# Performance work log

Hardware: AMD Instinct MI355X
Metric: run time of the kernel (lower is better)

The kernel has to match this reference:

```python
"""Hybrid bidirectional encoder layer (1 layer) with parallel head groups.

Inputs:
  x         (BATCH, SEQ, D_MODEL)   residual stream
  norm_w    (D_MODEL,)              pre-RMSNorm gain
  w_in      (D_MODEL, 4*CONV_WIDTH + 4*ATTN_WIDTH)  single combined input projection
  conv_w    (CONV_K, CONV_WIDTH)    depthwise centred width-3 convolution
  conv_b    (CONV_WIDTH,)           convolution bias
  q_norm_w  (HEAD_DIM,)             per-head query RMS gain (QK-norm)
  k_norm_w  (HEAD_DIM,)             per-head key RMS gain (QK-norm)
  rel_bias  (NUM_BUCKETS, ATTN_HEADS)  T5 relative-position bias table (shared by all layers)
  w_out     (MIX_WIDTH, D_MODEL)    single output projection over concatenated head groups
Output:
  (BATCH, SEQ, D_MODEL)
"""
import math
import jax, jax.numpy as jnp
from jax import lax

D_MODEL = 1024
BATCH = 2
SEQ = 16384
DEPTH = 1

MIX_WIDTH = D_MODEL
CONV_WIDTH = MIX_WIDTH // 2
ATTN_HEADS = 8
HEAD_DIM = (MIX_WIDTH - CONV_WIDTH) // ATTN_HEADS
ATTN_WIDTH = ATTN_HEADS * HEAD_DIM
CONV_K = 3
DILATED_CONFIGS = ((128, 1), (512, 4), (2048, 16))
Q_BLOCK = 128
NUM_BUCKETS = 32
MAX_DISTANCE = 1024
EPS = 1e-6
NEG = -1e30


def rmsnorm(x, w):
    xf = x.astype(jnp.float32)
    y = xf * lax.rsqrt(jnp.mean(xf * xf, axis=-1, keepdims=True) + EPS)
    return (y * w.astype(jnp.float32)).astype(x.dtype)


def t5_bucket(rel):
    """Bidirectional T5 bucket of rel = key_pos - query_pos (tokens), int32 -> int32 in [0, NUM_BUCKETS)."""
    half_b = NUM_BUCKETS // 2
    max_exact = half_b // 2
    ret = jnp.where(rel > 0, half_b, 0)
    n = jnp.abs(rel)
    nf = jnp.maximum(n, 1).astype(jnp.float32)
    large = max_exact + (jnp.log(nf / max_exact) / math.log(MAX_DISTANCE / max_exact)
                         * (half_b - max_exact)).astype(jnp.int32)
    large = jnp.minimum(large, half_b - 1)
    return ret + jnp.where(n < max_exact, n, large)


def dilated_window_attention(q, k, v, rel_bias, window, dilation):
    """Centred dilated sliding-window attention for one (window, dilation) pair.

    q, k, v: (b, s, nh, dh) (already QK-normed). Each query at i attends to i + dilation*j,
    j in [-window/(2*dilation), window/(2*dilation)]. Keys are gathered by stride: the
    sequence is split into `dilation` residue classes, each a contiguous sequence on which
    the pattern becomes a band of half-width `half`, swept in Q_BLOCK-query banded blocks.
    Returns output (b, s, nh, dh) float32 and log-sum-exp of the logits (b, s, nh).
    """
    b, s, nh, dh = q.shape
    half = window // (2 * dilation)
    length = s // dilation
    n_blk = -(-length // Q_BLOCK)
    padded = n_blk * Q_BLOCK
    kb_len = Q_BLOCK + 2 * half
    bd = b * dilation

    def to_residue(t):
        t = t.reshape(b, length, dilation, nh, dh)
        return t.transpose(0, 2, 3, 1, 4).reshape(bd, nh, length, dh)

    qr = jnp.pad(to_residue(q), ((0, 0), (0, 0), (0, padded - length), (0, 0)))
    qr = qr.reshape(bd, nh, n_blk, Q_BLOCK, dh)
    pad_kv = ((0, 0), (0, 0), (half, padded - length + half), (0, 0))
    kr = jnp.pad(to_residue(k), pad_kv)
    vr = jnp.pad(to_residue(v), pad_kv)

    key_idx = jnp.arange(n_blk)[:, None] * Q_BLOCK + jnp.arange(kb_len)[None, :]
    kblk = kr[:, :, key_idx]
    vblk = vr[:, :, key_idx]

    logits = jnp.einsum('bhnqd,bhnkd->bhnqk', qr, kblk,
                        preferred_element_type=jnp.float32) * (dh ** -0.5)

    rel = jnp.arange(kb_len)[None, :] - half - jnp.arange(Q_BLOCK)[:, None]
    band = jnp.abs(rel) <= half
    buckets = t5_bucket(jnp.clip(rel, -half, half) * dilation)
    bias = rel_bias[buckets].astype(jnp.float32).transpose(2, 0, 1)
    key_pos = key_idx - half
    key_ok = (key_pos >= 0) & (key_pos < length)
    mask = band[None, :, :] & key_ok[:, None, :]
    logits = jnp.where(mask[None, None], logits + bias[None, :, None], NEG)

    m = jnp.max(logits, axis=-1, keepdims=True)
    p = jnp.exp(logits - m)
    denom = jnp.sum(p, axis=-1, keepdims=True)
    o = jnp.einsum('bhnqk,bhnkd->bhnqd', p, vblk.astype(jnp.float32)) / denom
    lse = (m + jnp.log(denom))[..., 0]

    o = o.reshape(bd, nh, padded, dh)[:, :, :length]
    o = o.reshape(b, dilation, nh, length, dh).transpose(0, 3, 1, 2, 4).reshape(b, s, nh, dh)
    lse = lse.reshape(bd, nh, padded)[:, :, :length]
    lse = lse.reshape(b, dilation, nh, length).transpose(0, 3, 1, 2).reshape(b, s, nh)
    return o, lse


def short_gated_conv(u, gate_b, gate_c, conv_w, conv_b):
    """y = B * conv_w3(C * u), depthwise centred width-3 convolution. u: (b, s, CONV_WIDTH)."""
    pad = (CONV_K - 1) // 2
    z = lax.conv_general_dilated(gate_c * u, conv_w[:, None, :].astype(u.dtype),
                                 window_strides=(1,), padding=((pad, pad),),
                                 dimension_numbers=('NWC', 'WIO', 'NWC'),
                                 feature_group_count=CONV_WIDTH)
    return gate_b * (z + conv_b.astype(u.dtype))


def setup_inputs(seed: int = 0) -> dict:
    key = jax.random.key(seed)
    ks = jax.random.split(key, 9)
    proj_cols = 4 * CONV_WIDTH + 4 * ATTN_WIDTH
    x = jax.random.normal(ks[0], (BATCH, SEQ, D_MODEL), jnp.float32)
    norm_w = 1.0 + 0.05 * jax.random.normal(ks[1], (D_MODEL,), jnp.float32)
    w_in = jax.random.normal(ks[2], (D_MODEL, proj_cols), jnp.float32) * D_MODEL ** -0.5
    conv_w = jax.random.normal(ks[3], (CONV_K, CONV_WIDTH), jnp.float32) * CONV_K ** -0.5
    conv_b = 0.01 * jax.random.normal(ks[4], (CONV_WIDTH,), jnp.float32)
    q_norm_w = 1.0 + 0.05 * jax.random.normal(ks[5], (HEAD_DIM,), jnp.float32)
    k_norm_w = 1.0 + 0.05 * jax.random.normal(ks[6], (HEAD_DIM,), jnp.float32)
    rel_bias = 0.5 * jax.random.normal(ks[7], (NUM_BUCKETS, ATTN_HEADS), jnp.float32)
    w_out = jax.random.normal(ks[8], (MIX_WIDTH, D_MODEL), jnp.float32) * MIX_WIDTH ** -0.5
    return {"x": x, "norm_w": norm_w, "w_in": w_in, "conv_w": conv_w, "conv_b": conv_b,
            "q_norm_w": q_norm_w, "k_norm_w": k_norm_w, "rel_bias": rel_bias, "w_out": w_out}


def reference(x, norm_w, w_in, conv_w, conv_b, q_norm_w, k_norm_w, rel_bias, w_out):
    b, s, _ = x.shape
    for _layer in range(DEPTH):
        h = rmsnorm(x, norm_w)
        proj = jnp.einsum('bsd,de->bse', h, w_in)
        c, a = CONV_WIDTH, ATTN_WIDTH
        splits = [c, 2 * c, 3 * c, 4 * c, 4 * c + a, 4 * c + 2 * a, 4 * c + 3 * a]
        u, g_b, g_c, z_conv, q, k, v, z_attn = jnp.split(proj, splits, axis=-1)

        y_conv = short_gated_conv(u, g_b, g_c, conv_w, conv_b) * jax.nn.silu(z_conv)

        q = rmsnorm(q.reshape(b, s, ATTN_HEADS, HEAD_DIM), q_norm_w)
        k = rmsnorm(k.reshape(b, s, ATTN_HEADS, HEAD_DIM), k_norm_w)
        v = v.reshape(b, s, ATTN_HEADS, HEAD_DIM)
        outs, lses = [], []
        for window, dilation in DILATED_CONFIGS:
            o_i, lse_i = dilated_window_attention(q, k, v, rel_bias, window, dilation)
            outs.append(o_i)
            lses.append(lse_i)
        mix = jax.nn.softmax(jnp.stack(lses, axis=0), axis=0)
        o = jnp.einsum('gbsh,gbshd->bshd', mix, jnp.stack(outs, axis=0))
        y_attn = o.reshape(b, s, ATTN_WIDTH).astype(x.dtype) * jax.nn.silu(z_attn)

        y = jnp.concatenate([y_conv, y_attn], axis=-1)
        x = x + jnp.einsum('bse,ed->bsd', y, w_out)
    return x
```

## Files before the change

kernel.hip:

```cpp
#include <hip/hip_runtime.h>
#include <cstdio>
#include <cstdint>

#ifndef PROBE_PHASE
#define PROBE_PHASE -1
#endif
#ifndef STAGE
#define STAGE 4
#endif

namespace pg8 {
#define PG8_LAS __attribute__((address_space(3)))
typedef unsigned short bf16_t;
typedef short bf16x8 __attribute__((ext_vector_type(8)));
typedef float f32x4 __attribute__((ext_vector_type(4)));
typedef unsigned u32x4 __attribute__((ext_vector_type(4)));
typedef unsigned u32x2 __attribute__((ext_vector_type(2)));
constexpr int BM = 256, BK = 64, HALF = 128, HTB = HALF * BK * 2, STAGE_BYTES = 8 * HTB, NXCD = 8, WGM = 8;

__host__ __device__ __forceinline__ int lds_byte(int r, int c) { const int st = (r >> 4) * 2 + (c >> 5), rr = r & 15, cc = c & 31, ob = rr * 64 + cc * 2; return st * 1024 + (ob ^ (((ob >> 9) & 1) << 5)); }
__host__ __device__ __forceinline__ void stage_rc(int b, int& R, int& C) { const int st = b / 1024, sb = b % 1024, swz = sb ^ (((sb >> 9) & 1) << 5); R = (st >> 1) * 16 + swz / 64; C = (st & 1) * 32 + (swz % 64) / 2; }

struct Unit { int pm, pn; };
struct Gemm { const bf16_t* A; const bf16_t* Bt; int M, N, K; };

struct StaticOrder {
    int nM, nN, nwg, G, c;
    __host__ __device__ void init(int M, int N, int G_, int c_) { nM = M / BM; nN = N / BM; nwg = nM * nN; G = G_; c = c_; }
    __host__ __device__ bool next(int i, Unit& u) const {
        const long L = (long)i * G + c; if (L >= nwg) return false;
        int wgid = (int)L; { const int q = nwg / NXCD, r = nwg % NXCD, xcd = wgid % NXCD, off = wgid / NXCD; wgid = (xcd < r ? xcd * (q + 1) : r * (q + 1) + (xcd - r) * q) + off; }
        const int nig = WGM * nN, gid = wgid / nig, fm = gid * WGM, gsz = (nM - fm) < WGM ? (nM - fm) : WGM;
        u.pm = fm + ((wgid % nig) % gsz); u.pn = (wgid % nig) / gsz; return true;
    }
};

__device__ __forceinline__ unsigned cvt_pk_bf16(float lo, float hi) { unsigned r; asm volatile("v_cvt_pk_bf16_f32 %0, %1, %2" : "=v"(r) : "v"(lo), "v"(hi)); return r; }
__device__ __forceinline__ float silu_f(float z) { return z * __builtin_amdgcn_rcpf(1.f + __builtin_amdgcn_exp2f(-1.4426950408889634f * z)); }

struct EpiProj {
    static constexpr bool PERM = false, AFTER_DRAIN = false;
    bf16_t *Y, *QKVZ; float *SBT, *SBG; PG8_LAS unsigned char* xl;
    __device__ __forceinline__ void operator()(const f32x4 (&acc)[2][2][4][2], const Unit& u, int wr, int wc, int fr, int fq) const {
        const int row0 = u.pm * BM + wr * 64 + fr;
        if (u.pn < 8) {
            const int lane = fr + 16 * fq, chl = 16 * wc + 4 * fq, ch0 = 64 * u.pn + chl;
            PG8_LAS float* X = (PG8_LAS float*)xl;
            const PG8_LAS float* CWl = (const PG8_LAS float*)(xl + 2048);
            f32x4 t[2][4], g[2][4];
#pragma unroll
            for (int ai = 0; ai < 2; ++ai)
#pragma unroll
                for (int m = 0; m < 4; ++m) {
                    const f32x4 uu = acc[ai][0][m][0], gb = acc[ai][0][m][1], gc = acc[ai][1][m][0], z = acc[ai][1][m][1];
                    t[ai][m] = gc * uu;
#pragma unroll
                    for (int i = 0; i < 4; ++i) g[ai][m][i] = gb[i] * silu_f(z[i]);
                }
#pragma unroll
            for (int ai = 0; ai < 2; ++ai) { const int grpi = 2 * ai + wr;
                if (fr == 0) *(PG8_LAS f32x4*)(X + (grpi * 2 + 0) * 64 + chl) = t[ai][0];
                if (fr == 15) *(PG8_LAS f32x4*)(X + (grpi * 2 + 1) * 64 + chl) = t[ai][3]; }
            if (wr == 0 && fr < 2) { *(f32x4*)(SBT + ((size_t)(u.pm * 4 + fr) * 512 + ch0)) = t[0][0]; if (fr == 0) *(f32x4*)(SBG + ((size_t)(u.pm * 2 + 0) * 512 + ch0)) = g[0][0]; }
            if (wr == 1 && fr >= 14) { *(f32x4*)(SBT + ((size_t)(u.pm * 4 + fr - 12) * 512 + ch0)) = t[1][3]; if (fr == 15) *(f32x4*)(SBG + ((size_t)(u.pm * 2 + 1) * 512 + ch0)) = g[1][3]; }
            asm volatile("s_waitcnt lgkmcnt(0)" ::: "memory"); __builtin_amdgcn_s_barrier(); asm volatile("" ::: "memory");
            const f32x4 w0 = *(const PG8_LAS f32x4*)(CWl + ch0), w1 = *(const PG8_LAS f32x4*)(CWl + 512 + ch0), w2 = *(const PG8_LAS f32x4*)(CWl + 1024 + ch0), cb = *(const PG8_LAS f32x4*)(CWl + 1536 + ch0);
            const int lprev = (lane & 48) | ((lane - 1) & 15), lnext = (lane & 48) | ((lane + 1) & 15);
#pragma unroll
            for (int ai = 0; ai < 2; ++ai) { const int grpi = 2 * ai + wr;
                const f32x4 xprev = *(const PG8_LAS f32x4*)(X + (((grpi + 3) & 3) * 2 + 1) * 64 + chl), xnext = *(const PG8_LAS f32x4*)(X + (((grpi + 1) & 3) * 2 + 0) * 64 + chl);
#pragma unroll
                for (int m = 0; m < 4; ++m) {
                    const f32x4 ps = m > 0 ? t[ai][m - 1] : xprev, ns = m < 3 ? t[ai][m + 1] : xnext, tc = t[ai][m];
                    f32x4 tp, tn;
#pragma unroll
                    for (int i = 0; i < 4; ++i) { tp[i] = __shfl(fr == 15 ? ps[i] : tc[i], lprev); tn[i] = __shfl(fr == 0 ? ns[i] : tc[i], lnext); }
                    const f32x4 y = g[ai][m] * (w0 * tp + w1 * tc + w2 * tn + cb);
                    const int rt = 128 * ai + 64 * wr + 16 * m + fr;
                    u32x2 yw; yw.x = cvt_pk_bf16(y[0], y[1]); yw.y = cvt_pk_bf16(y[2], y[3]);
                    if (rt != 0 && rt != 255) *(u32x2*)(Y + (size_t)(u.pm * BM + rt) * 1024 + ch0) = yw;
                }
            }
        } else {
            const int grp = (u.pn - 8) >> 1, head = 4 * ((u.pn - 8) & 1) + wc;
            bf16_t* dst = QKVZ + (size_t)grp * (size_t)(16u << 20);
            const int col0 = head * 64 + 8 * fq;
            f32x4 wv[2][2];
            if (grp < 2) { const PG8_LAS float* w = (const PG8_LAS float*)(xl + 10240) + 64 * grp;
#pragma unroll
                for (int bj = 0; bj < 2; ++bj)
#pragma unroll
                    for (int n = 0; n < 2; ++n) wv[bj][n] = *(const PG8_LAS f32x4*)(w + 32 * bj + 8 * fq + 4 * n); }
            const float sc = grp == 0 ? 0.125f * 1.4426950408889634f : 1.f;
#pragma unroll
            for (int ai = 0; ai < 2; ++ai)
#pragma unroll
                for (int m = 0; m < 4; ++m) {
                    f32x4 v[2][2];
#pragma unroll
                    for (int bj = 0; bj < 2; ++bj)
#pragma unroll
                        for (int n = 0; n < 2; ++n) v[bj][n] = acc[ai][bj][m][n];
                    if (grp < 2) {
                        float ss = 0.f;
#pragma unroll
                        for (int bj = 0; bj < 2; ++bj)
#pragma unroll
                            for (int n = 0; n < 2; ++n) ss += (v[bj][n][0] * v[bj][n][0] + v[bj][n][1] * v[bj][n][1]) + (v[bj][n][2] * v[bj][n][2] + v[bj][n][3] * v[bj][n][3]);
                        ss += __shfl_xor(ss, 16); ss += __shfl_xor(ss, 32);
                        const float rs = __builtin_amdgcn_rsqf(ss * (1.f / 64.f) + 1e-6f) * sc;
#pragma unroll
                        for (int bj = 0; bj < 2; ++bj)
#pragma unroll
                            for (int n = 0; n < 2; ++n) v[bj][n] = v[bj][n] * rs * wv[bj][n];
                    } else if (grp == 3) {
#pragma unroll
                        for (int bj = 0; bj < 2; ++bj)
#pragma unroll
                            for (int n = 0; n < 2; ++n)
#pragma unroll
                                for (int i = 0; i < 4; ++i) v[bj][n][i] = silu_f(v[bj][n][i]);
                    }
                    bf16_t* rowp = dst + (size_t)(row0 + ai * HALF + m * 16) * 512 + col0;
#pragma unroll
                    for (int bj = 0; bj < 2; ++bj) { u32x4 w; w.x = cvt_pk_bf16(v[bj][0][0], v[bj][0][1]); w.y = cvt_pk_bf16(v[bj][0][2], v[bj][0][3]); w.z = cvt_pk_bf16(v[bj][1][0], v[bj][1][1]); w.w = cvt_pk_bf16(v[bj][1][2], v[bj][1][3]);
                        *(u32x4*)(rowp + 32 * bj) = w; }
                }
        }
    }
};
struct EpiRes {
    static constexpr bool PERM = false, AFTER_DRAIN = false;
    const float* X; float* O; int ldc;
    __device__ __forceinline__ void operator()(const f32x4 (&acc)[2][2][4][2], const Unit& u, int wr, int wc, int fr, int fq) const {
        const int row0 = u.pm * BM + wr * 64 + fr, col0 = u.pn * BM + wc * 32 + 4 * fq;
#pragma unroll
        for (int ai = 0; ai < 2; ++ai)
#pragma unroll
            for (int m = 0; m < 4; ++m) { const size_t off = (size_t)(row0 + ai * HALF + m * 16) * ldc + col0;
#pragma unroll
                for (int bj = 0; bj < 2; ++bj)
#pragma unroll
                    for (int n = 0; n < 2; ++n) *(f32x4*)(O + off + bj * HALF + n * 16) = acc[ai][bj][m][n] + *(const f32x4*)(X + off + bj * HALF + n * 16); }
    }
};

template <class Epi, class Sched, bool ALIGN_EPI = false, bool SP2 = false>
__device__ __forceinline__ void gemm_phase(PG8_LAS unsigned char* lds, const Gemm g, const Sched& S, const Epi& E) {
    const int tid = threadIdx.x, wid = __builtin_amdgcn_readfirstlane(tid >> 6), lane = tid & 63, wr = wid >> 2, wc = wid & 3, fr = lane & 15, fq = lane >> 4;
    const int K = g.K, nt = K / BK;
    unsigned voffA[2], voffB[2];
#pragma unroll
    for (int i = 0; i < 2; ++i) { int R, C; stage_rc(tid * 16 + i * 8192, R, C);
        voffA[i] = (unsigned)(R * K + C) * 2u; voffB[i] = (unsigned)(R * K + C) * 2u; }
    const size_t kstep = (size_t)(BK * 2);
    const size_t hstep = (size_t)HALF * K * 2;
    const size_t tstep = 2 * hstep;
    const unsigned ldsw = (unsigned)wid * 1024u;
    const int aoff = lds_byte(wr * 64 + fr, fq * 8), boff = lds_byte(wc * 32 + fr, fq * 8);
#define PG8_SA(b, h) (((b) * 2 + (h)) * HTB)
#define PG8_SB(b, h) ((4 + (b) * 2 + (h)) * HTB)
#define PG8_STAGE(bufoff, gbase, voff) do { _Pragma("unroll") for (int _i = 0; _i < 2; ++_i) \
        __builtin_amdgcn_global_load_lds((const unsigned*)((const char*)(gbase) + (voff)[_i]), (PG8_LAS unsigned*)(lds + (bufoff) + ldsw + _i * 8192), 16, 0, 0); } while (0)
#define PG8_LDA(dst, b, h) do { _Pragma("unroll") for (int m = 0; m < 4; ++m) _Pragma("unroll") for (int k = 0; k < 2; ++k) dst[m][k] = *(const PG8_LAS bf16x8*)(lds + PG8_SA(b, h) + aoff + m * 2048 + k * 1024); } while (0)
#define PG8_LDB(dst, b, h) do { _Pragma("unroll") for (int n = 0; n < 2; ++n) _Pragma("unroll") for (int k = 0; k < 2; ++k) dst[n][k] = *(const PG8_LAS bf16x8*)(lds + PG8_SB(b, h) + boff + n * 2048 + k * 1024); } while (0)
#define PG8_MMA(ai, bj, At, Bt) do { __builtin_amdgcn_s_setprio(1); _Pragma("unroll") for (int m = 0; m < 4; ++m) _Pragma("unroll") for (int n = 0; n < 2; ++n) _Pragma("unroll") for (int k = 0; k < 2; ++k) \
        acc[ai][bj][m][n] = __builtin_amdgcn_mfma_f32_16x16x32_bf16(Bt[n][k], At[m][k], acc[ai][bj][m][n], 0, 0, 0); __builtin_amdgcn_s_setprio(0); } while (0)
#define PG8_WAIT_V(n) asm volatile("s_waitcnt vmcnt(" #n ")" ::: "memory")
#define PG8_WAIT_L(n) asm volatile("s_waitcnt lgkmcnt(" #n ")" ::: "memory")
#define PG8_BAR __builtin_amdgcn_s_barrier()
#define PG8_SCHED __builtin_amdgcn_sched_barrier(0)
    Unit cur, nxt; int ui = 0;
    if (!S.next(0, cur)) return;
    f32x4 acc[2][2][4][2];
#pragma unroll
    for (int a = 0; a < 2; ++a)
#pragma unroll
        for (int b = 0; b < 2; ++b)
#pragma unroll
            for (int m = 0; m < 4; ++m)
#pragma unroll
                for (int n = 0; n < 2; ++n) acc[a][b][m][n] = (f32x4){0.f, 0.f, 0.f, 0.f};
    bf16x8 At[4][2], B0[2][2], B1[2][2];
    const char* cA = (const char*)g.A + (size_t)cur.pm * tstep; const char* cB = (const char*)g.Bt + (size_t)cur.pn * tstep;
    if constexpr (SP2) {
        PG8_STAGE(PG8_SB(0, 0), cB, voffB); PG8_STAGE(PG8_SB(0, 1), cB + hstep, voffB); PG8_STAGE(PG8_SA(0, 0), cA, voffA); PG8_STAGE(PG8_SA(0, 1), cA + hstep, voffA);
        if (wr == 1) PG8_BAR;
        PG8_WAIT_V(2); PG8_BAR;
        PG8_STAGE(PG8_SB(1, 0), cB + kstep, voffB); PG8_STAGE(PG8_SA(1, 0), cA + kstep, voffA); PG8_STAGE(PG8_SB(1, 1), cB + hstep + kstep, voffB);
        PG8_WAIT_V(6); PG8_BAR;
    } else {
        PG8_STAGE(PG8_SB(0, 0), cB, voffB); PG8_STAGE(PG8_SA(0, 0), cA, voffA); PG8_STAGE(PG8_SB(0, 1), cB + hstep, voffB); PG8_STAGE(PG8_SA(0, 1), cA + hstep, voffA);
        if (wr == 1) PG8_BAR;
        PG8_WAIT_V(4); PG8_BAR;
        PG8_STAGE(PG8_SB(1, 0), cB + kstep, voffB); PG8_STAGE(PG8_SA(1, 0), cA + kstep, voffA); PG8_STAGE(PG8_SB(1, 1), cB + hstep + kstep, voffB);
        PG8_WAIT_V(6); PG8_BAR;
    }
    for (;;) {
        const bool has_next = S.next(ui + 1, nxt);
        const char* nA = has_next ? (const char*)g.A + (size_t)nxt.pm * tstep : cA; const char* nB = has_next ? (const char*)g.Bt + (size_t)nxt.pn * tstep : cB;
        for (int t = 0; t < nt; t += 2) {
            const bool last = (t == nt - 2);
            const char* a1 = cA + (size_t)(t + 1) * kstep;
            const char* a2 = last ? nA : cA + (size_t)(t + 2) * kstep; const char* b2 = last ? nB : cB + (size_t)(t + 2) * kstep;
            const char* a3 = a2 + kstep; const char* b3 = b2 + kstep;
            if constexpr (SP2) {
            PG8_LDB(B0, 0, 0); PG8_LDB(B1, 0, 1); PG8_SCHED; PG8_LDA(At, 0, 0); PG8_STAGE(PG8_SA(1, 1), a1 + hstep, voffA);
            PG8_WAIT_V(8); PG8_WAIT_L(0); PG8_BAR; PG8_MMA(0, 0, At, B0); PG8_MMA(0, 1, At, B1); PG8_BAR; PG8_SCHED;
            PG8_LDA(At, 0, 1); PG8_STAGE(PG8_SB(0, 0), b2, voffB); PG8_STAGE(PG8_SB(0, 1), b2 + hstep, voffB); PG8_STAGE(PG8_SA(0, 0), a2, voffA);
            PG8_WAIT_V(8); PG8_WAIT_L(0); PG8_BAR; PG8_MMA(1, 0, At, B0); PG8_MMA(1, 1, At, B1); PG8_BAR; PG8_SCHED;
            PG8_LDB(B0, 1, 0); PG8_LDB(B1, 1, 1); PG8_SCHED; PG8_LDA(At, 1, 0); PG8_STAGE(PG8_SA(0, 1), a2 + hstep, voffA);
            PG8_WAIT_V(8); PG8_WAIT_L(0); PG8_BAR; PG8_MMA(0, 0, At, B0); PG8_MMA(0, 1, At, B1); PG8_BAR; PG8_SCHED;
            PG8_LDA(At, 1, 1); PG8_STAGE(PG8_SB(1, 0), b3, voffB); PG8_STAGE(PG8_SB(1, 1), b3 + hstep, voffB); PG8_STAGE(PG8_SA(1, 0), a3, voffA);
            PG8_WAIT_V(8); PG8_WAIT_L(0); PG8_BAR; PG8_MMA(1, 0, At, B0); PG8_MMA(1, 1, At, B1); PG8_BAR; PG8_SCHED;
            } else {
            PG8_LDB(B0, 0, 0); PG8_SCHED; PG8_LDA(At, 0, 0); PG8_STAGE(PG8_SA(1, 1), a1 + hstep, voffA);
            PG8_WAIT_L(8); PG8_BAR; PG8_WAIT_L(0); PG8_MMA(0, 0, At, B0); PG8_BAR; PG8_SCHED;
            PG8_LDB(B1, 0, 1); PG8_STAGE(PG8_SB(0, 0), b2, voffB);
            PG8_BAR; PG8_WAIT_L(0); PG8_MMA(0, 1, At, B1); PG8_BAR;
            PG8_LDA(At, 0, 1); PG8_STAGE(PG8_SA(0, 0), a2, voffA);
            PG8_BAR; PG8_WAIT_L(0); PG8_MMA(1, 0, At, B0); PG8_BAR; PG8_SCHED;
            PG8_STAGE(PG8_SB(0, 1), b2 + hstep, voffB);
            PG8_WAIT_V(6); PG8_BAR; PG8_MMA(1, 1, At, B1); PG8_BAR;
            PG8_LDB(B0, 1, 0); PG8_SCHED; PG8_LDA(At, 1, 0); PG8_STAGE(PG8_SA(0, 1), a2 + hstep, voffA);
            PG8_WAIT_L(8); PG8_BAR; PG8_WAIT_L(0); PG8_MMA(0, 0, At, B0); PG8_BAR; PG8_SCHED;
            PG8_LDB(B1, 1, 1); PG8_STAGE(PG8_SB(1, 0), b3, voffB);
            PG8_BAR; PG8_WAIT_L(0); PG8_MMA(0, 1, At, B1); PG8_BAR;
            PG8_LDA(At, 1, 1); PG8_STAGE(PG8_SA(1, 0), a3, voffA);
            PG8_BAR; PG8_WAIT_L(0); PG8_MMA(1, 0, At, B0); PG8_BAR; PG8_SCHED;
            PG8_STAGE(PG8_SB(1, 1), b3 + hstep, voffB);
            PG8_WAIT_V(6); PG8_BAR; PG8_MMA(1, 1, At, B1); PG8_BAR;
            }
        }
        if constexpr (ALIGN_EPI) { if (wr == 0) PG8_BAR; }
        E(acc, cur, wr, wc, fr, fq);
        if (!has_next) break;
#pragma unroll
        for (int a = 0; a < 2; ++a)
#pragma unroll
            for (int b = 0; b < 2; ++b)
#pragma unroll
                for (int m = 0; m < 4; ++m)
#pragma unroll
                    for (int n = 0; n < 2; ++n) acc[a][b][m][n] = (f32x4){0.f, 0.f, 0.f, 0.f};
        cur = nxt; cA = nA; cB = nB; ++ui;
        if constexpr (ALIGN_EPI) { if (wr == 1) PG8_BAR; }
    }
    PG8_WAIT_V(0);
    if constexpr (!ALIGN_EPI) { if (wr == 0) PG8_BAR; }
    PG8_BAR;
#undef PG8_SA
#undef PG8_SB
#undef PG8_STAGE
#undef PG8_LDA
#undef PG8_LDB
#undef PG8_MMA
#undef PG8_WAIT_V
#undef PG8_WAIT_L
#undef PG8_BAR
#undef PG8_SCHED
}
}

constexpr int D_MODEL = 1024, BATCH = 2, SEQ = 16384, M = BATCH * SEQ, NPROJ = 4096, AW = 512, NHEAD = 8;
constexpr int NWAVES = 8;
constexpr size_t MiB = 1u << 20;
constexpr size_t WS_CTL = 0, CTL_ZERO_BYTES = 1 * MiB;
constexpr size_t WS_TBG = 1 * MiB;
constexpr size_t WS_WIN = 2 * MiB;
constexpr size_t WS_WOUT = 10 * MiB;
constexpr size_t WS_LP4 = 12 * MiB, WS_LP16 = 13 * MiB;
constexpr size_t WS_XN = 16 * MiB;
constexpr size_t WS_SBT = 80 * MiB, WS_SBG = 82 * MiB;
constexpr size_t WS_Q = 144 * MiB, WS_K = 176 * MiB, WS_V = 208 * MiB, WS_ZG = 240 * MiB;
constexpr size_t WS_OP4 = 272 * MiB, WS_OP16 = 304 * MiB;
constexpr size_t WS_Y = 336 * MiB;
constexpr size_t WS_END = 400 * MiB;
constexpr int CW_BAR = 4096;

constexpr int RING_OFF = 0, RING_BYTES = 131072;
constexpr int LDSCTL_OFF = 146432, MISC_OFF = LDSCTL_OFF + 320;
constexpr int LDS_BYTES = 147456;
constexpr int XL_OFF = 131072;
static_assert(XL_OFF + 10752 <= LDSCTL_OFF, "LDS map");

#define GAS __attribute__((address_space(1)))
#define LAS __attribute__((address_space(3)))
typedef unsigned short bf16;
typedef unsigned v4u __attribute__((ext_vector_type(4)));
typedef float f32x4 __attribute__((ext_vector_type(4)));
typedef float f32x16 __attribute__((ext_vector_type(16)));
typedef short bf16x8 __attribute__((ext_vector_type(8)));
typedef short s16x4 __attribute__((ext_vector_type(4)));
typedef GAS unsigned gu32;
#define RLX_AGENT __ATOMIC_RELAXED, __HIP_MEMORY_SCOPE_AGENT
#define LDS_WAIT() asm volatile("s_waitcnt lgkmcnt(0)" ::: "memory")
__device__ __forceinline__ unsigned f2bf(float f) { unsigned u = __builtin_bit_cast(unsigned, f); return (u + 0x7fffu + ((u >> 16) & 1u)) >> 16; }
__device__ __forceinline__ unsigned pk2(float lo, float hi) { return f2bf(lo) | (f2bf(hi) << 16); }
__device__ __forceinline__ float bf2f(unsigned short b) { return __builtin_bit_cast(float, (unsigned)b << 16); }
__device__ __forceinline__ float bflo(unsigned w) { return __builtin_bit_cast(float, w << 16); }
__device__ __forceinline__ float bfhi(unsigned w) { return __builtin_bit_cast(float, w & 0xffff0000u); }

#define XB_TMO      128
#define XB_XCNT(j)  (256  + 64 * (j))
#define XB_XSUB(j)  (1280 + 64 * (j))
#define XB_XGEN(j)  (2304 + 64 * (j))
#define XB_TOP      3328
#define XB_TOPGEN   3392
#define XCD_BAR_WORDS 3456
#define XB_SPIN_CAP (1u << 18)
__device__ __forceinline__ unsigned xb_ld(unsigned* p)              { return __hip_atomic_load(p, __ATOMIC_RELAXED, __HIP_MEMORY_SCOPE_AGENT); }
__device__ __forceinline__ unsigned xb_add(unsigned* p, unsigned v) { return __hip_atomic_fetch_add(p, v, __ATOMIC_RELAXED, __HIP_MEMORY_SCOPE_AGENT); }
__device__ __forceinline__ unsigned xb_xcc_id() { return (unsigned)__builtin_amdgcn_s_getreg((3 << 11) | 20) & 0xFu; }
#define XB_SPIN(cond, bar) do { unsigned _sp = 0; while (cond) { __builtin_amdgcn_s_sleep(1); \
    if ((++_sp & 255u) == 0u) { if (xb_ld(&(bar)[XB_TMO])) break; if (_sp > XB_SPIN_CAP) { atomicAdd(&(bar)[XB_TMO], 1u); break; } } } } while (0)
struct XcdBarrier { unsigned* bar; unsigned x; volatile LAS unsigned* st; };
__device__ __forceinline__ XcdBarrier xcd_barrier_post(unsigned* bar, volatile LAS unsigned* st) {
    XcdBarrier b; b.bar = bar; b.x = xb_xcc_id(); b.st = st;
    if (threadIdx.x == 0) (void)xb_add(&bar[XB_XCNT(b.x)], 1u);
    return b;
// ... 169 lines not shown
        if (k0_ < 0 || k0_ + 32 > D.L) { _Pragma("unroll") for (int rr = 0; rr < 16; ++rr) { const int key_ = k0_ + crow(rr, hi); if (key_ < 0 || key_ >= D.L) a_[rr] = -1e30f; } } \
        _Pragma("unroll") for (int d0 = 0; d0 < 4; ++d0) { const bf16x8 kf_ = *(const LAS bf16x8*)(tb_ + (2 * d0 + hi) * AT_KCH + r32 * 16); \
            a_ = __builtin_amdgcn_mfma_f32_32x32x16_bf16(kf_, qr[d0], a_, 0, 0, 0); } \
        _Pragma("unroll") for (int rr = 0; rr < 16; ++rr) { a_[rr] = __builtin_amdgcn_exp2f(a_[rr]); lsum += a_[rr]; } \
        v4u pw0_, pw1_; pw0_.x = cvtpk_s(a_[0], a_[1]); pw0_.y = cvtpk_s(a_[2], a_[3]); pw0_.z = cvtpk_s(a_[4], a_[5]); pw0_.w = cvtpk_s(a_[6], a_[7]); \
        pw1_.x = cvtpk_s(a_[8], a_[9]); pw1_.y = cvtpk_s(a_[10], a_[11]); pw1_.z = cvtpk_s(a_[12], a_[13]); pw1_.w = cvtpk_s(a_[14], a_[15]); \
        const LAS unsigned char* vb_ = tb_ + vaddr; \
        { s16x4 l0 = vtr(vb_), h0 = vtr(vb_ + 512), l1 = vtr(vb_ + AT_VPC), h1 = vtr(vb_ + AT_VPC + 512); \
          o0 = __builtin_amdgcn_mfma_f32_32x32x16_bf16(__builtin_bit_cast(bf16x8, pw0_), (bf16x8){l0[0], l0[1], l0[2], l0[3], h0[0], h0[1], h0[2], h0[3]}, o0, 0, 0, 0); \
          o0 = __builtin_amdgcn_mfma_f32_32x32x16_bf16(__builtin_bit_cast(bf16x8, pw1_), (bf16x8){l1[0], l1[1], l1[2], l1[3], h1[0], h1[1], h1[2], h1[3]}, o0, 0, 0, 0); } \
        { s16x4 l2 = vtr(vb_ + 2 * AT_VPC), h2 = vtr(vb_ + 2 * AT_VPC + 512), l3 = vtr(vb_ + 3 * AT_VPC), h3 = vtr(vb_ + 3 * AT_VPC + 512); \
          o1 = __builtin_amdgcn_mfma_f32_32x32x16_bf16(__builtin_bit_cast(bf16x8, pw0_), (bf16x8){l2[0], l2[1], l2[2], l2[3], h2[0], h2[1], h2[2], h2[3]}, o1, 0, 0, 0); \
          o1 = __builtin_amdgcn_mfma_f32_32x32x16_bf16(__builtin_bit_cast(bf16x8, pw1_), (bf16x8){l3[0], l3[1], l3[2], l3[3], h3[0], h3[1], h3[2], h3[3]}, o1, 0, 0, 0); } } while (0)
    TaskD D = unit_decode<FINAL>(F.vcu, u0);
    STAGE_LOAD(D); LOADQN(D);
    int tb_ch = -1;
    for (int u = u0; u < u1; ++u) {
        const TaskD Dn = unit_decode<FINAL>(F.vcu, u + 1 < u1 ? u + 1 : u);
        AT_BAR();
#pragma unroll
        for (int t_ = 0; t_ < AT_NT; ++t_) *(LAS bf16x8*)(L0 + t_ * AT_TILE + sdst) = st[t_];
        if (tb_ch != D.c * 8 + D.h) { tb_ch = D.c * 8 + D.h; if (F.tid < 192) tbl[F.tid] = F.TBG[tb_ch * 192 + F.tid]; }
#pragma unroll
        for (int d0 = 0; d0 < 4; ++d0) qr[d0] = qn[d0];
        AT_BAR();
        STAGE_LOAD(Dn); LOADQN(Dn);
        const int i0w = D.i0 + 32 * w;
        v4u p4[4], p16[4], zg[4]; float l4[4], l16[4];
#define FIN_LOAD(i) do { const int row = (i) * 8 + (lane >> 3), ch = lane & 7; const unsigned tok = (unsigned)(D.tok0 + i0w + row); const unsigned eo = tok * AW + D.hq + ch * 8; \
            p4[i] = *(const v4u*)(F.OP4 + eo); p16[i] = *(const v4u*)(F.OP16 + eo); zg[i] = *(const v4u*)(F.ZG + eo); l4[i] = F.LP4[tok * 8 + D.h]; l16[i] = F.LP16[tok * 8 + D.h]; } while (0)
        if (FINAL) { FIN_LOAD(0); }
        f32x16 o0 = {}, o1 = {}; float lsum = 0.f;
        CHUNK(0); CHUNK(1); CHUNK(2); CHUNK(3); CHUNK(4);
        lsum += __shfl_xor(lsum, 32);
#pragma unroll
        for (int rr = 0; rr < 16; rr += 2) {
            const unsigned a01 = cvtpk_s(o0[rr], o0[rr + 1]), b01 = cvtpk_s(o1[rr], o1[rr + 1]);
            const int q0 = crow(rr, hi), q1 = crow(rr + 1, hi);
            stgb[q0 * 64 + r32] = (unsigned short)(a01 & 0xffffu); stgb[q1 * 64 + r32] = (unsigned short)(a01 >> 16);
            stgb[q0 * 64 + 32 + r32] = (unsigned short)(b01 & 0xffffu); stgb[q1 * 64 + 32 + r32] = (unsigned short)(b01 >> 16);
        }
        if (FINAL) { if (hi == 0) lw[r32] = lsum; FIN_LOAD(1); FIN_LOAD(2); FIN_LOAD(3); }
        else { if (hi == 0) { float* lp = F.LP4 + (size_t)(D.c - 1) * (size_t)(256u << 10) + (unsigned)((D.tok0 + D.dil * (i0w + r32)) * 8 + D.h); *lp = lsum; } }
#pragma unroll
        for (int i = 0; i < 4; ++i) {
            const int row = i * 8 + (lane >> 3), ch = lane & 7;
            const unsigned tok = (unsigned)(D.tok0 + D.dil * (i0w + row));
            const v4u ov = *(const LAS v4u*)(stgb + row * 64 + ch * 8);
            if (!FINAL) {
                *(v4u*)(F.OP4 + (size_t)(D.c - 1) * (size_t)(16u << 20) + (tok * AW + D.hq + ch * 8)) = ov;
            } else {
                const float inv = 1.f / (lw[row] + l4[i] + l16[i]);
                float y[8];
                y[0] = (bflo(ov.x) + bflo(p4[i].x) + bflo(p16[i].x)) * inv * bflo(zg[i].x); y[1] = (bfhi(ov.x) + bfhi(p4[i].x) + bfhi(p16[i].x)) * inv * bfhi(zg[i].x);
                y[2] = (bflo(ov.y) + bflo(p4[i].y) + bflo(p16[i].y)) * inv * bflo(zg[i].y); y[3] = (bfhi(ov.y) + bfhi(p4[i].y) + bfhi(p16[i].y)) * inv * bfhi(zg[i].y);
                y[4] = (bflo(ov.z) + bflo(p4[i].z) + bflo(p16[i].z)) * inv * bflo(zg[i].z); y[5] = (bfhi(ov.z) + bfhi(p4[i].z) + bfhi(p16[i].z)) * inv * bfhi(zg[i].z);
                y[6] = (bflo(ov.w) + bflo(p4[i].w) + bflo(p16[i].w)) * inv * bflo(zg[i].w); y[7] = (bfhi(ov.w) + bfhi(p4[i].w) + bfhi(p16[i].w)) * inv * bfhi(zg[i].w);
                v4u wv; wv.x = cvtpk_s(y[0], y[1]); wv.y = cvtpk_s(y[2], y[3]); wv.z = cvtpk_s(y[4], y[5]); wv.w = cvtpk_s(y[6], y[7]);
                *(v4u*)(F.Y + (tok * D_MODEL + 512 + D.hq + ch * 8)) = wv;
            }
        }
        D = Dn;
    }
    AT_BAR();
#undef STAGE_LOAD
#undef LOADQN
#undef CHUNK
#undef FIN_LOAD
}
__device__ __forceinline__ void conv_fixup_row(Frame& F, int idx, int lane) {
    const int pm = idx >> 1, last = idx & 1;
    const float* tcp = F.SBT + (size_t)(pm * 4 + (last ? 3 : 0)) * 512 + 8 * lane;
    const bool hasp = last || (pm % (SEQ / 256) != 0), hasn = !last || (pm % (SEQ / 256) != SEQ / 256 - 1);
    const float* tpp = last ? F.SBT + (size_t)(pm * 4 + 2) * 512 + 8 * lane : F.SBT + (size_t)((hasp ? pm - 1 : pm) * 4 + 3) * 512 + 8 * lane;
    const float* tnp = last ? F.SBT + (size_t)((hasn ? pm + 1 : pm) * 4 + 0) * 512 + 8 * lane : F.SBT + (size_t)(pm * 4 + 1) * 512 + 8 * lane;
    const float* gp = F.SBG + (size_t)(pm * 2 + last) * 512 + 8 * lane;
    float y[8];
#pragma unroll
    for (int i = 0; i < 8; ++i) {
        const float tp = hasp ? tpp[i] : 0.f, tn = hasn ? tnp[i] : 0.f;
        y[i] = gp[i] * (F.conv_w[8 * lane + i] * tp + F.conv_w[512 + 8 * lane + i] * tcp[i] + F.conv_w[1024 + 8 * lane + i] * tn + F.conv_b[8 * lane + i]);
    }
    v4u w; w.x = cvtpk_s(y[0], y[1]); w.y = cvtpk_s(y[2], y[3]); w.z = cvtpk_s(y[4], y[5]); w.w = cvtpk_s(y[6], y[7]);
    *(v4u*)(F.Y + (size_t)(pm * 256 + (last ? 255 : 0)) * D_MODEL + 8 * lane) = w;
}
__device__ __forceinline__ void attn_pass_a(Frame& F) {
    attn_units<false>(F);
    const int gw = F.vcu * NWAVES + F.wave, NGW = F.G * NWAVES;
    for (int idx = gw; idx < 2 * (M / 256); idx += NGW) conv_fixup_row(F, idx, F.lane);
}
__device__ __forceinline__ void attn_pass_b(Frame& F) {
    attn_units<true>(F);
}

struct Args { const float* in[9]; float* out; unsigned char* ws; int ph_lo, ph_hi; };
__global__ void __launch_bounds__(NWAVES * 64, 2) mega(Args args) {
    extern __shared__ __attribute__((aligned(16))) unsigned char lds[];
    Frame F;
    F.lds = (LAS unsigned char*)lds;
    F.MISC = (volatile LAS unsigned*)(F.lds + MISC_OFF);
    F.tid = threadIdx.x; F.lane = F.tid & 63; F.wave = __builtin_amdgcn_readfirstlane(F.tid >> 6);
    F.G = gridDim.x; { const int bx = blockIdx.x; F.vcu = (F.G % 8 == 0) ? (bx % 8) * (F.G / 8) + bx / 8 : bx; }
    unsigned char* ws = args.ws;
    F.ctl = (gu32*)(ws + WS_CTL);
    F.x = args.in[0]; F.norm_w = args.in[1]; F.w_in = args.in[2]; F.conv_w = args.in[3]; F.conv_b = args.in[4]; F.qw = args.in[5]; F.kw = args.in[6]; F.rel_bias = args.in[7]; F.w_out = args.in[8];
    F.out = args.out;
    F.WinT = (bf16*)(ws + WS_WIN); F.WoutT = (bf16*)(ws + WS_WOUT); F.XN = (bf16*)(ws + WS_XN);
    F.SBT = (float*)(ws + WS_SBT); F.SBG = (float*)(ws + WS_SBG); F.Q = (bf16*)(ws + WS_Q); F.K = (bf16*)(ws + WS_K); F.V = (bf16*)(ws + WS_V); F.ZG = (bf16*)(ws + WS_ZG);
    F.OP4 = (bf16*)(ws + WS_OP4); F.OP16 = (bf16*)(ws + WS_OP16); F.Y = (bf16*)(ws + WS_Y);
    F.TBG = (float*)(ws + WS_TBG); F.LP4 = (float*)(ws + WS_LP4); F.LP16 = (float*)(ws + WS_LP16);
// ... 57 lines not shown
```

Measured before the change: 514.2 us.

## Prefetch residual into output GEMM mainloop, use DPP shifts, move z-SiLU to attention epilogue

The output-projection GEMM now issues loads of the residual X inside its K-loop and adds them into the accumulators mid-loop, so the epilogue only stores. The XPRE path fully unrolls the loop with a fixed 16 iterations, which assumes nt equals 16. The conv epilogue replaces __shfl lane exchanges with DPP row shifts, and the SiLU on z_attn moves from the projection epilogue to the attention final epilogue. The control-area zeroing shrinks from 1 MiB to 32 KiB.

```diff
diff --git a/kernel.hip b/kernel.hip
--- a/kernel.hip
+++ b/kernel.hip
@@ -39,7 +39,7 @@
 __device__ __forceinline__ float silu_f(float z) { return z * __builtin_amdgcn_rcpf(1.f + __builtin_amdgcn_exp2f(-1.4426950408889634f * z)); }
 
 struct EpiProj {
-    static constexpr bool PERM = false, AFTER_DRAIN = false;
+    static constexpr bool PERM = false, AFTER_DRAIN = false, XPRE = false;
     bf16_t *Y, *QKVZ; float *SBT, *SBG; PG8_LAS unsigned char* xl;
     __device__ __forceinline__ void operator()(const f32x4 (&acc)[2][2][4][2], const Unit& u, int wr, int wc, int fr, int fq) const {
         const int row0 = u.pm * BM + wr * 64 + fr;
@@ -65,7 +65,6 @@
             if (wr == 1 && fr >= 14) { *(f32x4*)(SBT + ((size_t)(u.pm * 4 + fr - 12) * 512 + ch0)) = t[1][3]; if (fr == 15) *(f32x4*)(SBG + ((size_t)(u.pm * 2 + 1) * 512 + ch0)) = g[1][3]; }
             asm volatile("s_waitcnt lgkmcnt(0)" ::: "memory"); __builtin_amdgcn_s_barrier(); asm volatile("" ::: "memory");
             const f32x4 w0 = *(const PG8_LAS f32x4*)(CWl + ch0), w1 = *(const PG8_LAS f32x4*)(CWl + 512 + ch0), w2 = *(const PG8_LAS f32x4*)(CWl + 1024 + ch0), cb = *(const PG8_LAS f32x4*)(CWl + 1536 + ch0);
-            const int lprev = (lane & 48) | ((lane - 1) & 15), lnext = (lane & 48) | ((lane + 1) & 15);
 #pragma unroll
             for (int ai = 0; ai < 2; ++ai) { const int grpi = 2 * ai + wr;
                 const f32x4 xprev = *(const PG8_LAS f32x4*)(X + (((grpi + 3) & 3) * 2 + 1) * 64 + chl), xnext = *(const PG8_LAS f32x4*)(X + (((grpi + 1) & 3) * 2 + 0) * 64 + chl);
@@ -74,7 +73,9 @@
                     const f32x4 ps = m > 0 ? t[ai][m - 1] : xprev, ns = m < 3 ? t[ai][m + 1] : xnext, tc = t[ai][m];
                     f32x4 tp, tn;
 #pragma unroll
-                    for (int i = 0; i < 4; ++i) { tp[i] = __shfl(fr == 15 ? ps[i] : tc[i], lprev); tn[i] = __shfl(fr == 0 ? ns[i] : tc[i], lnext); }
+                    for (int i = 0; i < 4; ++i) {
+                        tp[i] = __builtin_bit_cast(float, __builtin_amdgcn_update_dpp(0, __builtin_bit_cast(int, fr == 15 ? ps[i] : tc[i]), 0x121, 0xf, 0xf, false));
+                        tn[i] = __builtin_bit_cast(float, __builtin_amdgcn_update_dpp(0, __builtin_bit_cast(int, fr == 0 ? ns[i] : tc[i]), 0x12F, 0xf, 0xf, false)); }
                     const f32x4 y = g[ai][m] * (w0 * tp + w1 * tc + w2 * tn + cb);
                     const int rt = 128 * ai + 64 * wr + 16 * m + fr;
                     u32x2 yw; yw.x = cvt_pk_bf16(y[0], y[1]); yw.y = cvt_pk_bf16(y[2], y[3]);
@@ -113,13 +114,6 @@
                         for (int bj = 0; bj < 2; ++bj)
 #pragma unroll
                             for (int n = 0; n < 2; ++n) v[bj][n] = v[bj][n] * rs * wv[bj][n];
-                    } else if (grp == 3) {
-#pragma unroll
-                        for (int bj = 0; bj < 2; ++bj)
-#pragma unroll
-                            for (int n = 0; n < 2; ++n)
-#pragma unroll
-                                for (int i = 0; i < 4; ++i) v[bj][n][i] = silu_f(v[bj][n][i]);
                     }
                     bf16_t* rowp = dst + (size_t)(row0 + ai * HALF + m * 16) * 512 + col0;
 #pragma unroll
@@ -130,8 +124,23 @@
     }
 };
 struct EpiRes {
-    static constexpr bool PERM = false, AFTER_DRAIN = false;
+    static constexpr bool PERM = false, AFTER_DRAIN = false, XPRE = true;
     const float* X; float* O; int ldc;
+    __device__ __forceinline__ void xissue(const Unit& u, int it, int wr, int wc, int fr, int fq, f32x4 (&xv)[4]) const {
+        const int ai = it >> 2, bj = (it >> 1) & 1, m0 = 2 * (it & 1);
+        const float* ba = X + ((size_t)(u.pm * BM + ai * HALF + m0 * 16) * ldc + u.pn * BM + bj * HALF);
+        const float* bb = ba + (size_t)16 * ldc;
+        const unsigned voff = (unsigned)(((wr * 64 + fr) * ldc + wc * 32 + 4 * fq) * 4);
+        asm volatile("global_load_dwordx4 %0, %4, %5\n\tglobal_load_dwordx4 %1, %4, %5 offset:64\n\tglobal_load_dwordx4 %2, %4, %6\n\tglobal_load_dwordx4 %3, %4, %6 offset:64"
+                     : "=&v"(xv[0]), "=&v"(xv[1]), "=&v"(xv[2]), "=&v"(xv[3]) : "v"(voff), "s"(ba), "s"(bb) : "memory");
+    }
+    __device__ __forceinline__ void xadd(f32x4 (&acc)[2][2][4][2], int it, f32x4 (&xv)[4]) const {
+        asm volatile("" : "+v"(xv[0]), "+v"(xv[1]), "+v"(xv[2]), "+v"(xv[3]));
+#define XA(AI, BJ, M0) do { acc[AI][BJ][M0][0] += xv[0]; acc[AI][BJ][M0][1] += xv[1]; acc[AI][BJ][M0 + 1][0] += xv[2]; acc[AI][BJ][M0 + 1][1] += xv[3]; } while (0)
+        switch (it) { case 0: XA(0, 0, 0); break; case 1: XA(0, 0, 2); break; case 2: XA(0, 1, 0); break; case 3: XA(0, 1, 2); break;
+                      case 4: XA(1, 0, 0); break; case 5: XA(1, 0, 2); break; case 6: XA(1, 1, 0); break; default: XA(1, 1, 2); break; }
+#undef XA
+    }
     __device__ __forceinline__ void operator()(const f32x4 (&acc)[2][2][4][2], const Unit& u, int wr, int wc, int fr, int fq) const {
         const int row0 = u.pm * BM + wr * 64 + fr, col0 = u.pn * BM + wc * 32 + 4 * fq;
 #pragma unroll
@@ -141,7 +150,7 @@
 #pragma unroll
                 for (int bj = 0; bj < 2; ++bj)
 #pragma unroll
-                    for (int n = 0; n < 2; ++n) *(f32x4*)(O + off + bj * HALF + n * 16) = acc[ai][bj][m][n] + *(const f32x4*)(X + off + bj * HALF + n * 16); }
+                    for (int n = 0; n < 2; ++n) *(f32x4*)(O + off + bj * HALF + n * 16) = acc[ai][bj][m][n]; }
     }
 };
 
@@ -181,7 +190,7 @@
             for (int m = 0; m < 4; ++m)
 #pragma unroll
                 for (int n = 0; n < 2; ++n) acc[a][b][m][n] = (f32x4){0.f, 0.f, 0.f, 0.f};
-    bf16x8 At[4][2], B0[2][2], B1[2][2];
+    bf16x8 At[4][2], B0[2][2], B1[2][2]; f32x4 xv[4];
     const char* cA = (const char*)g.A + (size_t)cur.pm * tstep; const char* cB = (const char*)g.Bt + (size_t)cur.pn * tstep;
     if constexpr (SP2) {
         PG8_STAGE(PG8_SB(0, 0), cB, voffB); PG8_STAGE(PG8_SB(0, 1), cB + hstep, voffB); PG8_STAGE(PG8_SA(0, 0), cA, voffA); PG8_STAGE(PG8_SA(0, 1), cA + hstep, voffA);
@@ -199,18 +208,25 @@
     for (;;) {
         const bool has_next = S.next(ui + 1, nxt);
         const char* nA = has_next ? (const char*)g.A + (size_t)nxt.pm * tstep : cA; const char* nB = has_next ? (const char*)g.Bt + (size_t)nxt.pn * tstep : cB;
-        for (int t = 0; t < nt; t += 2) {
+        if constexpr (Epi::XPRE) {
+#pragma unroll
+        for (int t = 0; t < 16; t += 2) {
             const bool last = (t == nt - 2);
             const char* a1 = cA + (size_t)(t + 1) * kstep;
             const char* a2 = last ? nA : cA + (size_t)(t + 2) * kstep; const char* b2 = last ? nB : cB + (size_t)(t + 2) * kstep;
             const char* a3 = a2 + kstep; const char* b3 = b2 + kstep;
             if constexpr (SP2) {
+            if constexpr (Epi::XPRE) E.xissue(cur, t >> 1, wr, wc, fr, fq, xv);
             PG8_LDB(B0, 0, 0); PG8_LDB(B1, 0, 1); PG8_SCHED; PG8_LDA(At, 0, 0); PG8_STAGE(PG8_SA(1, 1), a1 + hstep, voffA);
-            PG8_WAIT_V(8); PG8_WAIT_L(0); PG8_BAR; PG8_MMA(0, 0, At, B0); PG8_MMA(0, 1, At, B1); PG8_BAR; PG8_SCHED;
+            if constexpr (Epi::XPRE) PG8_WAIT_V(12); else PG8_WAIT_V(8);
+            PG8_WAIT_L(0); PG8_BAR; PG8_MMA(0, 0, At, B0); PG8_MMA(0, 1, At, B1); PG8_BAR; PG8_SCHED;
             PG8_LDA(At, 0, 1); PG8_STAGE(PG8_SB(0, 0), b2, voffB); PG8_STAGE(PG8_SB(0, 1), b2 + hstep, voffB); PG8_STAGE(PG8_SA(0, 0), a2, voffA);
-            PG8_WAIT_V(8); PG8_WAIT_L(0); PG8_BAR; PG8_MMA(1, 0, At, B0); PG8_MMA(1, 1, At, B1); PG8_BAR; PG8_SCHED;
+            if constexpr (Epi::XPRE) PG8_WAIT_V(12); else PG8_WAIT_V(8);
+            PG8_WAIT_L(0); PG8_BAR; PG8_MMA(1, 0, At, B0); PG8_MMA(1, 1, At, B1); PG8_BAR; PG8_SCHED;
             PG8_LDB(B0, 1, 0); PG8_LDB(B1, 1, 1); PG8_SCHED; PG8_LDA(At, 1, 0); PG8_STAGE(PG8_SA(0, 1), a2 + hstep, voffA);
-            PG8_WAIT_V(8); PG8_WAIT_L(0); PG8_BAR; PG8_MMA(0, 0, At, B0); PG8_MMA(0, 1, At, B1); PG8_BAR; PG8_SCHED;
+            PG8_WAIT_V(8); PG8_WAIT_L(0); PG8_BAR;
+            if constexpr (Epi::XPRE) E.xadd(acc, t >> 1, xv);
+            PG8_MMA(0, 0, At, B0); PG8_MMA(0, 1, At, B1); PG8_BAR; PG8_SCHED;
             PG8_LDA(At, 1, 1); PG8_STAGE(PG8_SB(1, 0), b3, voffB); PG8_STAGE(PG8_SB(1, 1), b3 + hstep, voffB); PG8_STAGE(PG8_SA(1, 0), a3, voffA);
             PG8_WAIT_V(8); PG8_WAIT_L(0); PG8_BAR; PG8_MMA(1, 0, At, B0); PG8_MMA(1, 1, At, B1); PG8_BAR; PG8_SCHED;
             } else {
@@ -231,6 +247,46 @@
             PG8_STAGE(PG8_SB(1, 1), b3 + hstep, voffB);
             PG8_WAIT_V(6); PG8_BAR; PG8_MMA(1, 1, At, B1); PG8_BAR;
             }
+                }
+        } else {
+        for (int t = 0; t < nt; t += 2) {
+            const bool last = (t == nt - 2);
+            const char* a1 = cA + (size_t)(t + 1) * kstep;
+            const char* a2 = last ? nA : cA + (size_t)(t + 2) * kstep; const char* b2 = last ? nB : cB + (size_t)(t + 2) * kstep;
+            const char* a3 = a2 + kstep; const char* b3 = b2 + kstep;
+            if constexpr (SP2) {
+            if constexpr (Epi::XPRE) E.xissue(cur, t >> 1, wr, wc, fr, fq, xv);
+            PG8_LDB(B0, 0, 0); PG8_LDB(B1, 0, 1); PG8_SCHED; PG8_LDA(At, 0, 0); PG8_STAGE(PG8_SA(1, 1), a1 + hstep, voffA);
+            if constexpr (Epi::XPRE) PG8_WAIT_V(12); else PG8_WAIT_V(8);
+            PG8_WAIT_L(0); PG8_BAR; PG8_MMA(0, 0, At, B0); PG8_MMA(0, 1, At, B1); PG8_BAR; PG8_SCHED;
+            PG8_LDA(At, 0, 1); PG8_STAGE(PG8_SB(0, 0), b2, voffB); PG8_STAGE(PG8_SB(0, 1), b2 + hstep, voffB); PG8_STAGE(PG8_SA(0, 0), a2, voffA);
+            if constexpr (Epi::XPRE) PG8_WAIT_V(12); else PG8_WAIT_V(8);
+            PG8_WAIT_L(0); PG8_BAR; PG8_MMA(1, 0, At, B0); PG8_MMA(1, 1, At, B1); PG8_BAR; PG8_SCHED;
+            PG8_LDB(B0, 1, 0); PG8_LDB(B1, 1, 1); PG8_SCHED; PG8_LDA(At, 1, 0); PG8_STAGE(PG8_SA(0, 1), a2 + hstep, voffA);
+            PG8_WAIT_V(8); PG8_WAIT_L(0); PG8_BAR;
+            if constexpr (Epi::XPRE) E.xadd(acc, t >> 1, xv);
+            PG8_MMA(0, 0, At, B0); PG8_MMA(0, 1, At, B1); PG8_BAR; PG8_SCHED;
+            PG8_LDA(At, 1, 1); PG8_STAGE(PG8_SB(1, 0), b3, voffB); PG8_STAGE(PG8_SB(1, 1), b3 + hstep, voffB); PG8_STAGE(PG8_SA(1, 0), a3, voffA);
+            PG8_WAIT_V(8); PG8_WAIT_L(0); PG8_BAR; PG8_MMA(1, 0, At, B0); PG8_MMA(1, 1, At, B1); PG8_BAR; PG8_SCHED;
+            } else {
+            PG8_LDB(B0, 0, 0); PG8_SCHED; PG8_LDA(At, 0, 0); PG8_STAGE(PG8_SA(1, 1), a1 + hstep, voffA);
+            PG8_WAIT_L(8); PG8_BAR; PG8_WAIT_L(0); PG8_MMA(0, 0, At, B0); PG8_BAR; PG8_SCHED;
+            PG8_LDB(B1, 0, 1); PG8_STAGE(PG8_SB(0, 0), b2, voffB);
+            PG8_BAR; PG8_WAIT_L(0); PG8_MMA(0, 1, At, B1); PG8_BAR;
+            PG8_LDA(At, 0, 1); PG8_STAGE(PG8_SA(0, 0), a2, voffA);
+            PG8_BAR; PG8_WAIT_L(0); PG8_MMA(1, 0, At, B0); PG8_BAR; PG8_SCHED;
+            PG8_STAGE(PG8_SB(0, 1), b2 + hstep, voffB);
+            PG8_WAIT_V(6); PG8_BAR; PG8_MMA(1, 1, At, B1); PG8_BAR;
+            PG8_LDB(B0, 1, 0); PG8_SCHED; PG8_LDA(At, 1, 0); PG8_STAGE(PG8_SA(0, 1), a2 + hstep, voffA);
+            PG8_WAIT_L(8); PG8_BAR; PG8_WAIT_L(0); PG8_MMA(0, 0, At, B0); PG8_BAR; PG8_SCHED;
+            PG8_LDB(B1, 1, 1); PG8_STAGE(PG8_SB(1, 0), b3, voffB);
+            PG8_BAR; PG8_WAIT_L(0); PG8_MMA(0, 1, At, B1); PG8_BAR;
+            PG8_LDA(At, 1, 1); PG8_STAGE(PG8_SA(1, 0), a3, voffA);
+            PG8_BAR; PG8_WAIT_L(0); PG8_MMA(1, 0, At, B0); PG8_BAR; PG8_SCHED;
+            PG8_STAGE(PG8_SB(1, 1), b3 + hstep, voffB);
+            PG8_WAIT_V(6); PG8_BAR; PG8_MMA(1, 1, At, B1); PG8_BAR;
+            }
+                }
         }
         if constexpr (ALIGN_EPI) { if (wr == 0) PG8_BAR; }
         E(acc, cur, wr, wc, fr, fq);
@@ -265,7 +321,7 @@
 constexpr int D_MODEL = 1024, BATCH = 2, SEQ = 16384, M = BATCH * SEQ, NPROJ = 4096, AW = 512, NHEAD = 8;
 constexpr int NWAVES = 8;
 constexpr size_t MiB = 1u << 20;
-constexpr size_t WS_CTL = 0, CTL_ZERO_BYTES = 1 * MiB;
+constexpr size_t WS_CTL = 0, CTL_ZERO_BYTES = 32768;
 constexpr size_t WS_TBG = 1 * MiB;
 constexpr size_t WS_WIN = 2 * MiB;
 constexpr size_t WS_WOUT = 10 * MiB;
@@ -541,10 +597,12 @@
             } else {
                 const float inv = 1.f / (lw[row] + l4[i] + l16[i]);
                 float y[8];
-                y[0] = (bflo(ov.x) + bflo(p4[i].x) + bflo(p16[i].x)) * inv * bflo(zg[i].x); y[1] = (bfhi(ov.x) + bfhi(p4[i].x) + bfhi(p16[i].x)) * inv * bfhi(zg[i].x);
-                y[2] = (bflo(ov.y) + bflo(p4[i].y) + bflo(p16[i].y)) * inv * bflo(zg[i].y); y[3] = (bfhi(ov.y) + bfhi(p4[i].y) + bfhi(p16[i].y)) * inv * bfhi(zg[i].y);
-                y[4] = (bflo(ov.z) + bflo(p4[i].z) + bflo(p16[i].z)) * inv * bflo(zg[i].z); y[5] = (bfhi(ov.z) + bfhi(p4[i].z) + bfhi(p16[i].z)) * inv * bfhi(zg[i].z);
-                y[6] = (bflo(ov.w) + bflo(p4[i].w) + bflo(p16[i].w)) * inv * bflo(zg[i].w); y[7] = (bfhi(ov.w) + bfhi(p4[i].w) + bfhi(p16[i].w)) * inv * bfhi(zg[i].w);
+#define SZ(x) pg8::silu_f(x)
+                y[0] = (bflo(ov.x) + bflo(p4[i].x) + bflo(p16[i].x)) * inv * SZ(bflo(zg[i].x)); y[1] = (bfhi(ov.x) + bfhi(p4[i].x) + bfhi(p16[i].x)) * inv * SZ(bfhi(zg[i].x));
+                y[2] = (bflo(ov.y) + bflo(p4[i].y) + bflo(p16[i].y)) * inv * SZ(bflo(zg[i].y)); y[3] = (bfhi(ov.y) + bfhi(p4[i].y) + bfhi(p16[i].y)) * inv * SZ(bfhi(zg[i].y));
+                y[4] = (bflo(ov.z) + bflo(p4[i].z) + bflo(p16[i].z)) * inv * SZ(bflo(zg[i].z)); y[5] = (bfhi(ov.z) + bfhi(p4[i].z) + bfhi(p16[i].z)) * inv * SZ(bfhi(zg[i].z));
+                y[6] = (bflo(ov.w) + bflo(p4[i].w) + bflo(p16[i].w)) * inv * SZ(bflo(zg[i].w)); y[7] = (bfhi(ov.w) + bfhi(p4[i].w) + bfhi(p16[i].w)) * inv * SZ(bfhi(zg[i].w));
+#undef SZ
                 v4u wv; wv.x = cvtpk_s(y[0], y[1]); wv.y = cvtpk_s(y[2], y[3]); wv.z = cvtpk_s(y[4], y[5]); wv.w = cvtpk_s(y[6], y[7]);
                 *(v4u*)(F.Y + (tok * D_MODEL + 512 + D.hq + ch * 8)) = wv;
             }
```

Result: faster. 501.2 us (-2.5%).
